# Kernel optimization log

Hardware: AMD Instinct MI355X
Metric: run time of the kernel (lower is better)

The kernel has to match this reference:

```python
import math
import jax
import jax.numpy as jnp
from jax import lax
import numpy as np


D_MODEL = 1024
BATCH = 4
SEQ = 4096
DEPTH = 2
DEC_BATCH = 2
DEC_SEQ = 16384

GRID_W = 64
PLE_DIM = 256
D_FF = 2816
QBLK = 128
NORM_EPS = 1e-6
ROPE_THETA = 10000.0
NEG_INF = -1e30

HA = 8
Q_RANK = 256
KV_RANK = 128
NOPE_A = 64
ROPE_A = 32
V_A = 64
QK_A = NOPE_A + ROPE_A

HD = 64
DIL_PAIRS = ((128, 1), (512, 4), (2048, 16))
N_GROUPS_B = 3
HPG_B = 4
N_HEADS_B = N_GROUPS_B * HPG_B
T5_BUCKETS = 32
T5_MAX_DIST = 1024

HC = 8
KVC = 2
GC = HC // KVC

N_BRANCH = 3
A_COLS = Q_RANK + KV_RANK + ROPE_A
B_COLS = 3 * N_HEADS_B * HD
C_COLS = (HC + 2 * KVC) * HD
IN_COLS = A_COLS + B_COLS + C_COLS


def rmsnorm(x, g):
    xf = x.astype(jnp.float32)
    y = xf * lax.rsqrt(jnp.mean(xf * xf, axis=-1, keepdims=True) + NORM_EPS)
    return (y * g.astype(jnp.float32)).astype(x.dtype)


def swiglu(x, w_in, w_out):
    a, b = jnp.split(x @ w_in, 2, axis=-1)
    return (jax.nn.silu(a) * b) @ w_out


def rope(x, pos):
    half = x.shape[-1] // 2
    freqs = (ROPE_THETA ** (-np.arange(half) / half)).astype(np.float32)
    ang = pos.astype(jnp.float32)[:, None] * jnp.asarray(freqs)[None, :]
    cos = jnp.cos(ang)[:, None, :].astype(x.dtype)
    sin = jnp.sin(ang)[:, None, :].astype(x.dtype)
    x1, x2 = x[..., :half], x[..., half:]
    return jnp.concatenate([x1 * cos - x2 * sin, x1 * sin + x2 * cos], axis=-1)


def dense_attn(q, k, v, scale):
    B, S, Hk, G, dk = q.shape
    nq = S // QBLK
    qb = q.reshape(B, nq, QBLK, Hk, G, dk).transpose(1, 0, 2, 3, 4, 5)

    def one_block(qi):
        s = jnp.einsum('bqhgd,bkhd->bhgqk', qi, k).astype(jnp.float32) * scale
        p = jax.nn.softmax(s, axis=-1).astype(v.dtype)
        return jnp.einsum('bhgqk,bkhd->bqhgd', p, v)

    o = lax.map(one_block, qb)
    return o.transpose(1, 0, 2, 3, 4, 5).reshape(B, S, Hk, G, v.shape[-1])


def t5_bucket(rel):
    nb = T5_BUCKETS // 2
    max_exact = nb // 2
    n = np.abs(rel)
    large = max_exact + (np.log(np.maximum(n, 1) / max_exact) / math.log(T5_MAX_DIST / max_exact) * (nb - max_exact)).astype(np.int32)
    large = np.minimum(large, nb - 1)
    return (rel > 0).astype(np.int32) * nb + np.where(n < max_exact, n, large).astype(np.int32)


def local_attn(q, k, v, bias, R):
    N, L, H, dh = q.shape
    nb = -(-L // R)
    Lp = nb * R
    qp = jnp.pad(q, ((0, 0), (0, Lp - L), (0, 0), (0, 0))).reshape(N, nb, R, H, dh)
    kpad = ((0, 0), (R, Lp - L + R), (0, 0), (0, 0))
    kb = jnp.pad(k, kpad).reshape(N, nb + 2, R, H, dh)
    vb = jnp.pad(v, kpad).reshape(N, nb + 2, R, H, dh)
    kw = jnp.concatenate([kb[:, :-2], kb[:, 1:-1], kb[:, 2:]], axis=2)
    vw = jnp.concatenate([vb[:, :-2], vb[:, 1:-1], vb[:, 2:]], axis=2)
    qpos = np.arange(Lp).reshape(nb, R)[:, :, None]
    kpos = (np.arange(nb)[:, None] * R - R + np.arange(3 * R)[None, :])[:, None, :]
    valid = (np.abs(kpos - qpos) <= R) & (kpos >= 0) & (kpos < L)
    s = jnp.einsum('nbqhd,nbkhd->nbhqk', qp, kw).astype(jnp.float32) * (dh ** -0.5) + bias
    s = jnp.where(jnp.asarray(valid)[None, :, None], s, NEG_INF)
    lse = jax.nn.logsumexp(s, axis=-1)
    p = jnp.exp(s - lse[..., None]).astype(v.dtype)
    o = jnp.einsum('nbhqk,nbkhd->nbqhd', p, vw).reshape(N, Lp, H, dh)[:, :L]
    lse = lse.transpose(0, 1, 3, 2).reshape(N, Lp, H)[:, :L]
    return o, lse


def dilated_group(q, k, v, tab, window, dil):
    B, S, H, dh = q.shape
    R = window // (2 * dil)
    L = S // dil

    def split(t):
        return t.reshape(B, L, dil, H, dh).transpose(0, 2, 1, 3, 4).reshape(B * dil, L, H, dh)

    qi = np.arange(R)[:, None]
    kj = np.arange(3 * R)[None, :]
    bucket = t5_bucket((kj - R - qi) * dil)
    bias = jnp.transpose(tab[bucket], (2, 0, 1)).astype(jnp.float32)
    o, lse = local_attn(split(q), split(k), split(v), bias, R)
    o = o.reshape(B, dil, L, H, dh).transpose(0, 2, 1, 3, 4).reshape(B, S, H, dh)
    lse = lse.reshape(B, dil, L, H).transpose(0, 2, 1, 3).reshape(B, S, H)
    return o, lse


def mla_mixer(a_in, pos, g_cq, g_ckv, w_uq, w_ukv, g_q, g_k):
    B, S, _ = a_in.shape
    c_q = rmsnorm(a_in[..., :Q_RANK], g_cq)
    c_kv = rmsnorm(a_in[..., Q_RANK:Q_RANK + KV_RANK], g_ckv)
    k_rope = a_in[..., Q_RANK + KV_RANK:][:, :, None, :]
    q = (c_q @ w_uq).reshape(B, S, HA, QK_A)
    kv = (c_kv @ w_ukv).reshape(B, S, HA, NOPE_A + V_A)
    q_nope = rmsnorm(q[..., :NOPE_A], g_q[:NOPE_A])
    q_rope = rope(rmsnorm(q[..., NOPE_A:], g_q[NOPE_A:]), pos)
    k_nope = rmsnorm(kv[..., :NOPE_A], g_k[:NOPE_A])
    k_rope = rope(rmsnorm(k_rope, g_k[NOPE_A:]), pos)
    q = jnp.concatenate([q_nope, q_rope], axis=-1)
    k = jnp.concatenate([k_nope, jnp.broadcast_to(k_rope, (B, S, HA, ROPE_A))], axis=-1)
    v = kv[..., NOPE_A:]
    o = dense_attn(q[:, :, :, None, :], k, v, QK_A ** -0.5)
    return o.reshape(B, S, HA * V_A)


def dilated_mixer(b_in, g_q, g_k, rel_bias):
    B, S, _ = b_in.shape
    qkv = b_in.reshape(B, S, 3, N_GROUPS_B, HPG_B, HD)
    q = rmsnorm(qkv[:, :, 0], g_q)
    k = rmsnorm(qkv[:, :, 1], g_k)
    v = qkv[:, :, 2]
    outs = []
    lses = []
    for g, (window, dil) in enumerate(DIL_PAIRS):
        tab = rel_bias[:, g * HPG_B:(g + 1) * HPG_B]
        o, l = dilated_group(q[:, :, g], k[:, :, g], v[:, :, g], tab, window, dil)
        outs.append(o)
        lses.append(l)
    outs = jnp.stack(outs, axis=0)
    lses = jnp.stack(lses, axis=0)
    alpha = jax.nn.softmax(lses, axis=0).astype(outs.dtype)
    o = jnp.sum(alpha[..., None] * outs, axis=0)
    return o.reshape(B, S, HPG_B * HD)


def axial_rope(t, row_pos, col_pos):
    h = t.shape[-1] // 2
    return jnp.concatenate([rope(t[..., :h], row_pos), rope(t[..., h:], col_pos)], axis=-1)


def axial_gqa_mixer(c_in, row_pos, col_pos, g_q, g_k):
    B, S, _ = c_in.shape
    q = c_in[..., :HC * HD].reshape(B, S, HC, HD)
    k = c_in[..., HC * HD:(HC + KVC) * HD].reshape(B, S, KVC, HD)
    v = c_in[..., (HC + KVC) * HD:].reshape(B, S, KVC, HD)
    q = axial_rope(rmsnorm(q, g_q), row_pos, col_pos)
    k = axial_rope(rmsnorm(k, g_k), row_pos, col_pos)
    o = dense_attn(q.reshape(B, S, KVC, GC, HD), k, v, HD ** -0.5)
    return o.reshape(B, S, HC * HD)


def _layer(x, pe, W, i, pos, row_pos, col_pos):
    B, S, _ = x.shape
    x = x + 0.5 * swiglu(rmsnorm(x, W['g_ffn1'][i]), W['w_ffn1_in'][i], W['w_ffn1_out'][i])
    u = rmsnorm(x, W['g_mix'][i])
    proj = u @ W['w_in'][i]
    a_in = proj[..., :A_COLS]
    b_in = proj[..., A_COLS:A_COLS + B_COLS]
    c_in = proj[..., A_COLS + B_COLS:]
    o_a = mla_mixer(a_in, pos, W['g_cq'][i], W['g_ckv'][i], W['w_uq'][i], W['w_ukv'][i], W['g_qa'][i], W['g_ka'][i])
    o_b = dilated_mixer(b_in, W['g_qb'][i], W['g_kb'][i], W['rel_bias'])
    o_c = axial_gqa_mixer(c_in, row_pos, col_pos, W['g_qc'][i], W['g_kc'][i])
    gates = jax.nn.sigmoid(u @ W['w_gate'][i] + W['b_gate'][i]).reshape(B, S, N_BRANCH, D_MODEL)
    merged = (gates[:, :, 0] * (o_a @ W['w_oa'][i])
              + gates[:, :, 1] * (o_b @ W['w_ob'][i])
              + gates[:, :, 2] * (o_c @ W['w_oc'][i]))
    x = x + merged @ W['w_out'][i]
    x = x + 0.5 * swiglu(rmsnorm(x, W['g_ffn2'][i]), W['w_ffn2_in'][i], W['w_ffn2_out'][i])
    g = jax.nn.sigmoid(rmsnorm(x, W['g_ple'][i]) @ W['w_pg'][i])
    return x + g * (pe @ W['w_ple'][i])


def _trunk(x, p, W):
    S = x.shape[1]
    rows = S // GRID_W
    pos = jnp.arange(S, dtype=jnp.int32)
    row_pos = jnp.repeat(jnp.arange(rows, dtype=jnp.int32), GRID_W)
    col_pos = pos % GRID_W
    for i in range(DEPTH):
        x = _layer(x, p[i], W, i, pos, row_pos, col_pos)
    return x


def setup_inputs(seed: int = 0) -> dict:
    key = jax.random.key(seed)
    keys = jax.random.split(key, 32)
    cnt = [0]

    def nk():
        k = keys[cnt[0]]
        cnt[0] += 1
        return k

    def nrm(shape, fan_in):
        return jax.random.normal(nk(), shape, jnp.float32) * (fan_in ** -0.5)

    def gain(shape):
        return 1.0 + 0.05 * jax.random.normal(nk(), shape, jnp.float32)

    L = DEPTH
    return {
        'x_prompt': jax.random.normal(nk(), (BATCH, SEQ, D_MODEL), jnp.float32),
        'x_sample': jax.random.normal(nk(), (DEC_BATCH, DEC_SEQ, D_MODEL), jnp.float32),
        'p_prompt': jax.random.normal(nk(), (DEPTH, BATCH, SEQ, PLE_DIM), jnp.float32),
        'p_sample': jax.random.normal(nk(), (DEPTH, DEC_BATCH, DEC_SEQ, PLE_DIM), jnp.float32),
        'g_ffn1': gain((L, D_MODEL)),
        'w_ffn1_in': nrm((L, D_MODEL, 2 * D_FF), D_MODEL),
        'w_ffn1_out': nrm((L, D_FF, D_MODEL), D_FF),
        'g_mix': gain((L, D_MODEL)),
        'w_in': nrm((L, D_MODEL, IN_COLS), D_MODEL),
        'g_cq': gain((L, Q_RANK)),
        'g_ckv': gain((L, KV_RANK)),
        'w_uq': nrm((L, Q_RANK, HA * QK_A), Q_RANK),
        'w_ukv': nrm((L, KV_RANK, HA * (NOPE_A + V_A)), KV_RANK),
        'g_qa': gain((L, QK_A)),
        'g_ka': gain((L, QK_A)),
        'g_qb': gain((L, HD)),
        'g_kb': gain((L, HD)),
        'rel_bias': 0.5 * jax.random.normal(nk(), (T5_BUCKETS, N_HEADS_B), jnp.float32),
        'g_qc': gain((L, HD)),
        'g_kc': gain((L, HD)),
        'w_gate': nrm((L, D_MODEL, N_BRANCH * D_MODEL), D_MODEL),
        'b_gate': 0.1 * jax.random.normal(nk(), (L, N_BRANCH * D_MODEL), jnp.float32),
        'w_oa': nrm((L, HA * V_A, D_MODEL), HA * V_A),
        'w_ob': nrm((L, HPG_B * HD, D_MODEL), HPG_B * HD),
        'w_oc': nrm((L, HC * HD, D_MODEL), HC * HD),
        'w_out': nrm((L, D_MODEL, D_MODEL), D_MODEL),
        'g_ffn2': gain((L, D_MODEL)),
        'w_ffn2_in': nrm((L, D_MODEL, 2 * D_FF), D_MODEL),
        'w_ffn2_out': nrm((L, D_FF, D_MODEL), D_FF),
        'g_ple': gain((L, D_MODEL)),
        'w_pg': nrm((L, D_MODEL, D_MODEL), D_MODEL),
        'w_ple': nrm((L, PLE_DIM, D_MODEL), PLE_DIM),
    }


def reference(x_prompt, x_sample, p_prompt, p_sample, g_ffn1, w_ffn1_in, w_ffn1_out, g_mix, w_in,
              g_cq, g_ckv, w_uq, w_ukv, g_qa, g_ka, g_qb, g_kb, rel_bias, g_qc, g_kc,
              w_gate, b_gate, w_oa, w_ob, w_oc, w_out, g_ffn2, w_ffn2_in, w_ffn2_out,
              g_ple, w_pg, w_ple):
    W = dict(g_ffn1=g_ffn1, w_ffn1_in=w_ffn1_in, w_ffn1_out=w_ffn1_out, g_mix=g_mix, w_in=w_in,
             g_cq=g_cq, g_ckv=g_ckv, w_uq=w_uq, w_ukv=w_ukv, g_qa=g_qa, g_ka=g_ka,
             g_qb=g_qb, g_kb=g_kb, rel_bias=rel_bias, g_qc=g_qc, g_kc=g_kc,
# ... rest of the reference not shown
```

## Files before the change

### kernel.hip

```cpp
#ifndef DUP
#define DUP -1
#endif
#include <hip/hip_runtime.h>
#include <hip/hip_cooperative_groups.h>
#include <stdint.h>
#include <cstdio>
namespace cg = cooperative_groups;

typedef unsigned short bf16_t;
typedef short bf16x8 __attribute__((ext_vector_type(8)));
typedef float f32x16 __attribute__((ext_vector_type(16)));
typedef float f32x4 __attribute__((ext_vector_type(4)));
typedef float f32x2 __attribute__((ext_vector_type(2)));
typedef unsigned u32x4 __attribute__((ext_vector_type(4)));
typedef unsigned u32x2 __attribute__((ext_vector_type(2)));
typedef __bf16 bf16x2_t __attribute__((ext_vector_type(2)));
#define DI __device__ __forceinline__
#define MFMA(a, b, c) __builtin_amdgcn_mfma_f32_32x32x16_bf16((a), (b), (c), 0, 0, 0)

constexpr int TC = 16384;
constexpr int DM = 1024;
constexpr int DFF = 2816;
constexpr float EPS = 1e-6f;
constexpr float LOG2E = 1.4426950408889634f;
// ... 226 lines not shown

template <int NJ> DI void resid_epilogue(float* __restrict__ x, bf16_t* __restrict__ xb, float* __restrict__ ssn, int mt, int nt, const float* cl, float scale) {
  constexpr int LPR = 16 * NJ, RPP = 256 / LPR, NP = 128 / RPP;
  const int tid = tid_(), c4 = (tid & (LPR - 1)) * 4, r0 = tid / LPR;
#pragma unroll 4
  for (int it = 0; it < NP; ++it) {
    const int row = r0 + RPP * it;
    const f32x4 c = *(const f32x4*)(cl + row * CLD + c4);
    const size_t gi = (size_t)(mt * 128 + row) * DM + nt * (64 * NJ) + c4;
    f32x4 xv = *(const f32x4*)(x + gi);
    xv = xv + scale * c;
    *(f32x4*)(x + gi) = xv;
    u32x2 p; p.x = pk2(xv[0], xv[1]); p.y = pk2(xv[2], xv[3]);
    *(u32x2*)(xb + (size_t)(mt * 128 + row) * LDX + nt * (64 * NJ) + c4) = p;
    float s_ = xv[0] * xv[0] + xv[1] * xv[1] + xv[2] * xv[2] + xv[3] * xv[3];
    if (NJ == 2) s_ += __shfl_xor(s_, 16);
    s_ += __shfl_xor(s_, 8); s_ += __shfl_xor(s_, 4); s_ += __shfl_xor(s_, 2); s_ += __shfl_xor(s_, 1);
    if ((tid & (LPR - 1)) == 0) atomicAdd(ssn + mt * 128 + row, s_);
  }
}

#define XB_TMO      128
#define XB_XCNT(j)  (256  + 64 * (j))
#define XB_XSUB(j)  (1280 + 64 * (j))
#define XB_XGEN(j)  (2304 + 64 * (j))
#define XB_TOP      3328
#define XB_TOPGEN   3392
#define XCD_BAR_WORDS 3456
#define XB_SPIN_CAP (1u << 22)
#define LAS __attribute__((address_space(3)))
DI unsigned xb_ld(unsigned* p)              { return __hip_atomic_load(p, __ATOMIC_RELAXED, __HIP_MEMORY_SCOPE_AGENT); }
DI unsigned xb_add(unsigned* p, unsigned v) { return __hip_atomic_fetch_add(p, v, __ATOMIC_RELAXED, __HIP_MEMORY_SCOPE_AGENT); }
DI unsigned xb_xcc_id() { return (unsigned)__builtin_amdgcn_s_getreg((3 << 11) | 20) & 0xFu; }
#define XB_SPIN(cond, bar) do { unsigned _sp = 0; while (cond) { __builtin_amdgcn_s_sleep(1); \
    if ((++_sp & 255u) == 0u) { if (xb_ld(&(bar)[XB_TMO])) break; if (_sp > XB_SPIN_CAP) { atomicAdd(&(bar)[XB_TMO], 1u); break; } } } } while (0)
struct XcdBarrier { unsigned* bar; unsigned x; volatile LAS unsigned* st; };
DI XcdBarrier xcd_barrier_post(unsigned* bar, volatile LAS unsigned* st) {
  XcdBarrier b; b.bar = bar; b.x = xb_xcc_id(); b.st = st;
  if (threadIdx.x == 0) (void)xb_add(&bar[XB_XCNT(b.x)], 1u);
  return b;
}
DI void xcd_barrier_complete(unsigned* bar, unsigned x, unsigned& nloc, unsigned& nx) {
  const unsigned G = gridDim.x * gridDim.y * gridDim.z;
  unsigned sum, cnt, mine, sp = 0u;
  for (;;) {
    sum = 0u; cnt = 0u; mine = 0u;
#pragma unroll
    for (unsigned j = 0; j < 16; ++j) { const unsigned c = xb_ld(&bar[XB_XCNT(j)]); sum += c; cnt += (c > 0u) ? 1u : 0u; mine = (j == x) ? c : mine; }
    if (sum == G) break;
    __builtin_amdgcn_s_sleep(1);
    if ((++sp & 255u) == 0u) { if (xb_ld(&bar[XB_TMO])) break; if (sp > XB_SPIN_CAP) { atomicAdd(&bar[XB_TMO], 1u); break; } }
  }
  nloc = mine > 0u ? mine : 1u; nx = cnt > 0u ? cnt : 1u;
}
DI void xcd_barrier(const XcdBarrier& b) {
  asm volatile("s_waitcnt vmcnt(0)" ::: "memory");
  __syncthreads();
  if (threadIdx.x == 0) {
    unsigned* bar = b.bar;
    __builtin_amdgcn_s_waitcnt(0);
    unsigned nloc = b.st[0], nx = b.st[1];
    if (nloc == 0u) { xcd_barrier_complete(bar, b.x, nloc, nx); b.st[0] = nloc; b.st[1] = nx; }
    const unsigned old = xb_add(&bar[XB_XSUB(b.x)], 1u);
    const unsigned gen = old / nloc;
    if (old + 1u == (gen + 1u) * nloc) {
      __builtin_amdgcn_fence(__ATOMIC_RELEASE, "agent");
      asm volatile("s_waitcnt vmcnt(0)" ::: "memory");
      const unsigned og = xb_add(&bar[XB_TOP], 1u);
      const unsigned tg = og / nx;
      if (og + 1u == (tg + 1u) * nx) xb_add(&bar[XB_TOPGEN], 1u);
      else XB_SPIN(xb_ld(&bar[XB_TOPGEN]) == tg, bar);
      __builtin_amdgcn_fence(__ATOMIC_ACQUIRE, "agent");
      xb_add(&bar[XB_XGEN(b.x)], 1u);
      asm volatile("s_waitcnt vmcnt(0)" ::: "memory");
    } else {
      XB_SPIN(xb_ld(&bar[XB_XGEN(b.x)]) == gen, bar);
      __builtin_amdgcn_fence(__ATOMIC_ACQUIRE, "agent");
      asm volatile("s_waitcnt vmcnt(0)" ::: "memory");
    }
  }
  __syncthreads();
}

struct Ctx {
  const Params* p;
  int chunk, layer;
  int S, sshift;
  float* x;
  const float* xin;
  const float* pe0; size_t pe_ls;
  char* ws;
  char* lds;
};
DI bf16_t* wsb(const Ctx& c, size_t off) { return (bf16_t*)(c.ws + off); }
DI float* ss_site(const Ctx& c, int layer, int site) { return (float*)(c.ws + OFF_SS) + ((size_t)layer * 6 + site) * TC; }
DI const bf16_t* wgt(const Ctx& c, size_t off) { return (const bf16_t*)(c.ws + OFF_W) + (size_t)c.layer * W_LAYER + off; }
DI const float* inl(const Ctx& c, int idx, size_t per_layer) { return c.p->in[idx] + (size_t)c.layer * per_layer; }

DI void phase_ffn_in(const Ctx& c, const bf16_t* A, size_t woff, int site) {
  const bf16_t* Bt = wgt(c, woff);
  bf16_t* act = wsb(c, OFF_ACT);
  const float* ss = ss_site(c, c.layer, site);
  float* cl = (float*)c.lds; float* rr = (float*)(c.lds + OFF_RR);
  const int tid = tid_();
  const int xcd_ = blockIdx.x & 7, slot_ = blockIdx.x >> 3, nslot_ = gridDim.x >> 3;
  for (int j_ = slot_; j_ < 16 * 44; j_ += nslot_) {
    const int mt = xcd_ * 16 + (j_ & 15), nt = j_ >> 4;
    f32x16 acc[2][2]; zero_acc<2>(acc);
    gemm_mainloop_reg<2>(A + (size_t)mt * 128 * LDX, LDX, Bt + (size_t)nt * 128 * LDX, LDX, DM, acc, c.lds);
    acc_to_lds<2>(acc, cl);
    if (tid < 128) rr[tid] = rsqrtf(ss[mt * 128 + tid] * (1.0f / DM) + EPS);
    __syncthreads();
    const int c4 = (tid & 15) * 4, r0 = tid >> 4;
#pragma unroll 2
    for (int it = 0; it < 8; ++it) {
      const int row = r0 + 16 * it;
      const float r = rr[row];
      const f32x4 a = *(const f32x4*)(cl + row * CLD + c4);
      const f32x4 b = *(const f32x4*)(cl + row * CLD + 64 + c4);
      float o[4];
#pragma unroll
      for (int e = 0; e < 4; ++e) { const float av = a[e] * r, bv = b[e] * r; o[e] = av * sigmoidf_(av) * bv; }
      u32x2 pq; pq.x = pk2(o[0], o[1]); pq.y = pk2(o[2], o[3]);
      *(u32x2*)(act + (size_t)(mt * 128 + row) * LDACT + nt * 64 + c4) = pq;
    }
    __syncthreads();
  }
}

#if DUP == 300
DI void phase_ffn_probe(const Ctx& c, const bf16_t* A, size_t woff, int site) {
  const bf16_t* Bt = wgt(c, woff);
  bf16_t* act = (bf16_t*)(c.ws + OFF_ACT + (size_t)110 * 1024 * 1024);
  const float* ss = ss_site(c, c.layer, site);
  float* cl = (float*)c.lds; float* rr = (float*)(c.lds + OFF_RR);
  const int tid = tid_();
  const int xcd_ = blockIdx.x & 7, slot_ = blockIdx.x >> 3, nslot_ = gridDim.x >> 3;
  for (int j_ = slot_; j_ < 16 * 44; j_ += nslot_) {
    const int mt = xcd_ * 16 + (j_ & 15), nt = j_ >> 4;
    f32x16 acc[2][2]; zero_acc<2>(acc);
    gemm_mainloop_reg<2>(A + (size_t)(mt & 1) * 128 * LDX, LDX, Bt + (size_t)(nt & 1) * 128 * LDX, LDX, DM, acc, c.lds);
    acc_to_lds<2>(acc, cl);
    if (tid < 128) rr[tid] = rsqrtf(ss[mt * 128 + tid] * (1.0f / DM) + EPS);
    __syncthreads();
    const int c4 = (tid & 15) * 4, r0 = tid >> 4;
#pragma unroll 2
    for (int it = 0; it < 8; ++it) {
      const int row = r0 + 16 * it;
      const float r = rr[row];
      const f32x4 a = *(const f32x4*)(cl + row * CLD + c4);
      const f32x4 b = *(const f32x4*)(cl + row * CLD + 64 + c4);
      float o[4];
#pragma unroll
      for (int e = 0; e < 4; ++e) { const float av = a[e] * r, bv = b[e] * r; o[e] = av * sigmoidf_(av) * bv; }
      u32x2 pq; pq.x = pk2(o[0], o[1]); pq.y = pk2(o[2], o[3]);
      *(u32x2*)(act + (size_t)(mt * 128 + row) * LDACT + nt * 64 + c4) = pq;
    }
    __syncthreads();
  }
}
#endif

DI void phase_resid_gemm(const Ctx& c, const bf16_t* A, int K, size_t woff, float scale, float* ssn) {
  const bf16_t* Bt = wgt(c, woff);
  bf16_t* xb = wsb(c, OFF_XB);
  float* cl = (float*)c.lds;
  const int xcd_ = blockIdx.x & 7, slot_ = blockIdx.x >> 3, nslot_ = gridDim.x >> 3;
  for (int j_ = slot_; j_ < 16 * 8; j_ += nslot_) {
    const int mt = xcd_ * 16 + (j_ & 15), nt = j_ >> 4;
    f32x16 acc[2][2]; zero_acc<2>(acc);
    gemm_mainloop_reg<2>(A + (size_t)mt * 128 * (K + PADK), K + PADK, Bt + (size_t)nt * 128 * (K + PADK), K + PADK, K, acc, c.lds);
    acc_to_lds<2>(acc, cl);
    __syncthreads();
    resid_epilogue<2>(c.x, xb, ssn, mt, nt, cl, scale);
    __syncthreads();
  }
}

DI void load_slot(const float* cl, int row, int col0, float (&v)[64]) {
#pragma unroll
  for (int q = 0; q < 16; ++q) { const f32x4 t = *(const f32x4*)(cl + row * CLD + col0 + q * 4); v[4 * q] = t[0]; v[4 * q + 1] = t[1]; v[4 * q + 2] = t[2]; v[4 * q + 3] = t[3]; }
}
template <int N> DI void store_bf16(bf16_t* dst, const float* v) {
#pragma unroll
  for (int q = 0; q < N / 8; ++q) { u32x4 p; p.x = pk2(v[8 * q], v[8 * q + 1]); p.y = pk2(v[8 * q + 2], v[8 * q + 3]); p.z = pk2(v[8 * q + 4], v[8 * q + 5]); p.w = pk2(v[8 * q + 6], v[8 * q + 7]); *(u32x4*)(dst + 8 * q) = p; }
}
template <int N> DI void rmsnorm_inplace(float* v, const float* __restrict__ g) {
  float s = 0.f;
#pragma unroll
  for (int i = 0; i < N; ++i) s += v[i] * v[i];
  const float r = rsqrtf(s * (1.0f / N) + EPS);
#pragma unroll
  for (int i = 0; i < N; ++i) v[i] = v[i] * r * g[i];
}
DI void rope32(float* v, const f32x2* __restrict__ tab  ) {
#pragma unroll
  for (int i = 0; i < 16; ++i) { const f32x2 cs = tab[i]; const float x1 = v[i], x2 = v[i + 16]; v[i] = x1 * cs.x - x2 * cs.y; v[i + 16] = x1 * cs.y + x2 * cs.x; }
}
DI void vt_write(const float* cl, const float* rr, int col0, int u, bf16_t* dst_row  , int dsh, int L, int pos0) {
  const int d = u & 63, th = u >> 6;
  float v[64];
#pragma unroll
  for (int i = 0; i < 64; ++i) v[i] = cl[(th * 64 + i) * CLD + col0 + d] * rr[th * 64 + i];
  const int p0 = pos0 + th * 64;
  if (dsh == 0) {
    store_bf16<64>(dst_row + p0, v);
  } else if (dsh == 2) {
#pragma unroll
    for (int rr_ = 0; rr_ < 4; ++rr_) {
      float t[16];
#pragma unroll
      for (int a = 0; a < 16; ++a) t[a] = v[4 * a + rr_];
      store_bf16<16>(dst_row + rr_ * L + (p0 >> 2), t);
    }
  } else {
#pragma unroll
    for (int rr_ = 0; rr_ < 16; ++rr_) {
      u32x2 p; p.x = pk2(v[rr_], v[16 + rr_]); p.y = pk2(v[32 + rr_], v[48 + rr_]);
      *(u32x2*)(dst_row + rr_ * L + (p0 >> 4)) = p;
    }
  }
}

DI void phase_proj(const Ctx& c) {
  const bf16_t* A = wsb(c, OFF_XB);
  const bf16_t* Bt = wgt(c, W_IN);
  const float* ss = ss_site(c, c.layer, 1);
  float* ss_cq = ss_site(c, c.layer, 4);
  float* ss_ckv = ss_site(c, c.layer, 5);
  float* cl = (float*)c.lds; float* rr = (float*)(c.lds + OFF_RR);
  const f32x2* rope = (const f32x2*)(c.ws + OFF_ROPE);
  const int tid0 = tid_();
  const int S = c.S, sshift = c.sshift;
  const int xcd_ = blockIdx.x & 7, slot_ = blockIdx.x >> 3, nslot_ = gridDim.x >> 3;
  for (int j_ = slot_; j_ < 16 * 28; j_ += nslot_) {
    const int mt = xcd_ * 16 + (j_ & 15), nt = j_ >> 4;
    f32x16 acc[2][2]; zero_acc<2>(acc);
    gemm_mainloop_reg<2>(A + (size_t)mt * 128 * LDX, LDX, Bt + (size_t)nt * 128 * LDX, LDX, DM, acc, c.lds);
    acc_to_lds<2>(acc, cl);
    const int tid = tid_(), half = __builtin_amdgcn_readfirstlane(tid >> 7), u = tid & 127;
    if (tid < 128) rr[tid] = rsqrtf(ss[mt * 128 + tid] * (1.0f / DM) + EPS);
    __syncthreads();
    const int slot = nt * 2 + half, col0 = half * 64;
    const int tl0 = mt * 128, seq = tl0 >> sshift, pos0 = tl0 & (S - 1);
    const bool is_vb = (slot >= 31 && slot < 43), is_vc = (slot == 53 || slot == 54);
    if (is_vb) {
      const int hb = slot - 31, dsh = 2 * (hb >> 2);
      bf16_t* dst = wsb(c, OFF_VTB) + ((size_t)(seq * 12 + hb) * 64 + (u & 63)) * (S + 64);
      vt_write(cl, rr, col0, u, dst, dsh, S >> dsh, pos0);
    } else if (is_vc) {
      const int hv = slot - 53;
      bf16_t* dst = wsb(c, OFF_VTC) + ((size_t)(seq * 2 + hv) * 64 + (u & 63)) * (S + 64);
      vt_write(cl, rr, col0, u, dst, 0, S, pos0);
    } else if (slot < 55) {
      const int row = u, tl = tl0 + row, pos = pos0 + row;
      const float r = rr[row];
      float v[64];
      load_slot(cl, row, col0, v);
#pragma unroll
      for (int i = 0; i < 64; ++i) v[i] *= r;
      if (slot < 6) {
        float s = 0.f;
#pragma unroll
        for (int i = 0; i < 64; ++i) s += v[i] * v[i];
        if (slot < 4) { store_bf16<64>(wsb(c, OFF_CQ) + (size_t)tl * LDCQ + slot * 64, v); atomicAdd(ss_cq + tl, s); }
        else { store_bf16<64>(wsb(c, OFF_CKV) + (size_t)tl * LDCKV + (slot - 4) * 64, v); atomicAdd(ss_ckv + tl, s); }
      } else if (slot == 6) {
        rmsnorm_inplace<32>(v, inl(c, 14, 96) + 64);
        rope32(v, rope + (size_t)pos * 16);
        bf16_t* dst = wsb(c, OFF_KA) + ((size_t)(seq * 8) * S + pos) * 96 + 64;
#pragma unroll
        for (int hh = 0; hh < 8; ++hh) store_bf16<32>(dst + (size_t)hh * S * 96, v);
      } else if (slot < 31) {
        const bool isq = slot < 19;
        const int hb = isq ? slot - 7 : slot - 19, dsh = 2 * (hb >> 2), L = S >> dsh;
        rmsnorm_inplace<64>(v, inl(c, isq ? 15 : 16, 64));
        const int srow = (pos & ((1 << dsh) - 1)) * L + (pos >> dsh);
        bf16_t* dst = wsb(c, isq ? OFF_QB : OFF_KB) + ((size_t)(seq * 12 + hb) * S + srow) * 64;
        store_bf16<64>(dst, v);
      } else {
        const bool isq = slot < 51;
        rmsnorm_inplace<64>(v, inl(c, isq ? 18 : 19, 64));
        bf16_t* dst = isq ? wsb(c, OFF_QC) + ((size_t)(seq * 8 + (slot - 43)) * S + pos) * 64
                          : wsb(c, OFF_KC) + ((size_t)(seq * 2 + (slot - 51)) * S + pos) * 64;
        asm volatile("" ::: "memory");
        rope32(v, rope + (size_t)(pos >> 6) * 16);
        store_bf16<32>(dst, v);
        asm volatile("" ::: "memory");
        rope32(v + 32, rope + (size_t)(pos & 63) * 16);
        store_bf16<32>(dst + 32, v + 32);
      }
    }
    __syncthreads();
  }
}

DI void phase_mlaup(const Ctx& c) {
  const float* ss_cq = ss_site(c, c.layer, 4);
  const float* ss_ckv = ss_site(c, c.layer, 5);
  float* cl = (float*)c.lds; float* rr = (float*)(c.lds + OFF_RR);
  const f32x2* rope = (const f32x2*)(c.ws + OFF_ROPE);
  const int tid0 = tid_();
  const int S = c.S, sshift = c.sshift;
  const int xcd_ = blockIdx.x & 7, slot_ = blockIdx.x >> 3, nslot_ = gridDim.x >> 3;
  for (int j_ = slot_; j_ < 16 * 14; j_ += nslot_) {
    const int mt = xcd_ * 16 + (j_ & 15), nt = j_ >> 4;
    const bool isq = nt < 6;
    f32x16 acc[2][2]; zero_acc<2>(acc);
    if (isq) gemm_mainloop_reg<2>(wsb(c, OFF_CQ) + (size_t)mt * 128 * LDCQ, LDCQ, wgt(c, W_UQ) + (size_t)nt * 128 * LDCQ, LDCQ, 256, acc, c.lds);
    else gemm_mainloop_reg<2>(wsb(c, OFF_CKV) + (size_t)mt * 128 * LDCKV, LDCKV, wgt(c, W_UKV) + (size_t)(nt - 6) * 128 * LDCKV, LDCKV, 128, acc, c.lds);
    acc_to_lds<2>(acc, cl);
    const int tid = tid_(), half = __builtin_amdgcn_readfirstlane(tid >> 7), u = tid & 127;
    if (tid < 128) rr[tid] = isq ? rsqrtf(ss_cq[mt * 128 + tid] * (1.0f / 256) + EPS) : rsqrtf(ss_ckv[mt * 128 + tid] * (1.0f / 128) + EPS);
    __syncthreads();
    const int col0 = half * 64;
    const int tl0 = mt * 128, seq = tl0 >> sshift, pos0 = tl0 & (S - 1);
    if (!isq && nt >= 10) {
      const int hv = (nt - 10) * 2 + half;
// ... 243 lines not shown
    const bool more1 = (i + 1 < nt), more2 = (i + 2 < nt);
    if (more2) GLK_((i + 2) * 64);
    if (more1) GLV_((i + 1) * 64);
    float mx = sc[0][0];
#pragma unroll
    for (int r = 1; r < 16; ++r) mx = fmaxf(mx, sc[0][r]);
#pragma unroll
    for (int r = 0; r < 16; ++r) mx = fmaxf(mx, sc[1][r]);
    mx = fmaxf(mx, __shfl_xor(mx, 32));
    if (__builtin_amdgcn_ballot_w64(mx > m + th) != 0) {
      const float mn = fmaxf(m, mx);
      const float alpha = __builtin_amdgcn_exp2f((m - mn) * cc);
      m = mn; l *= alpha;
#pragma unroll
      for (int r = 0; r < 16; ++r) { o[0][r] *= alpha; o[1][r] *= alpha; }
    }
    const char* kn = kbase + ((i + 1) & 1) * KST;
    f32x16 sn[2];
#pragma unroll
    for (int a = 0; a < 2; ++a)
#pragma unroll
      for (int r = 0; r < 16; ++r) sn[a][r] = 0.f;
#pragma unroll
    for (int ks = 0; ks < NKS; ++ks) {
      const bf16x8 k0 = *(const bf16x8*)(kn + k_rd + ks * 32);
      const bf16x8 k1 = *(const bf16x8*)(kn + k_rd + 32 * KROW + ks * 32);
      sn[0] = MFMA(k0, qf[ks], sn[0]);
      sn[1] = MFMA(k1, qf[ks], sn[1]);
    }
    const float mc = -m * cc;
    float ls = 0.f;
    bf16x8 pf[4];
#pragma unroll
    for (int a = 0; a < 2; ++a) {
#pragma unroll
      for (int r = 0; r < 16; ++r) { const float pv = __builtin_amdgcn_exp2f(fmaf(sc[a][r], cc, mc)); sc[a][r] = pv; ls += pv; }
#pragma unroll
      for (int s2 = 0; s2 < 2; ++s2) {
        u32x4 pk;
        pk.x = pk2(sc[a][8 * s2 + 0], sc[a][8 * s2 + 1]);
        pk.y = pk2(sc[a][8 * s2 + 2], sc[a][8 * s2 + 3]);
        pk.z = pk2(sc[a][8 * s2 + 4], sc[a][8 * s2 + 5]);
        pk.w = pk2(sc[a][8 * s2 + 6], sc[a][8 * s2 + 7]);
        pf[a * 2 + s2] = __builtin_bit_cast(bf16x8, pk);
      }
    }
    l += ls;
    const char* vs = vbase + (i & 1) * VST;
#pragma unroll
    for (int ks = 0; ks < 4; ++ks) {
      const bf16x8 v0 = *(const bf16x8*)(vs + v_rd + ks * 32);
      const bf16x8 v1 = *(const bf16x8*)(vs + v_rd + 32 * LROW + ks * 32);
      o[0] = MFMA(v0, pf[ks], o[0]);
      o[1] = MFMA(v1, pf[ks], o[1]);
    }
    if (more2) LSK_(kbase + (i & 1) * KST);
    if (more1) LSV_(vbase + ((i + 1) & 1) * VST);
    __syncthreads();
    sc[0] = sn[0]; sc[1] = sn[1];
  }
#undef GLK_
#undef GLV_
#undef LSK_
#undef LSV_
  const float lt = l + __shfl_xor(l, 32);
  const float inv = 1.0f / lt;
  bf16_t* orow = out + (size_t)(w * 32 + ql) * out_rs;
#pragma unroll
  for (int dt = 0; dt < 2; ++dt)
#pragma unroll
    for (int g = 0; g < 4; ++g) {
      u32x2 p; p.x = pk2(o[dt][4 * g] * inv, o[dt][4 * g + 1] * inv); p.y = pk2(o[dt][4 * g + 2] * inv, o[dt][4 * g + 3] * inv);
      *(u32x2*)(orow + dt * 32 + 8 * g + 4 * h) = p;
    }
}

constexpr bool ATT_PIPE = false;
constexpr int AQT = 2;
constexpr int QBLK = 128 * AQT;
DI void phase_attn(const Ctx& c) {
  const int S = c.S, nseq = TC / S, nqb = S / QBLK;
  const int n_mla = nseq * 8 * nqb, n_gqa = n_mla, n_dil = nseq * 12 * nqb;
  const float* bias = (const float*)(c.ws + OFF_BIAS);
  for (int item = blockIdx.x; item < n_mla + n_gqa + n_dil; item += gridDim.x) {
    if (item < n_mla) {
      const int hh = item & 7, rest = item >> 3, seq = rest / nqb, qb = rest - seq * nqb;
      const size_t hs = (size_t)(seq * 8 + hh) * S;
      if (ATT_PIPE) attn_dense<96>(wsb(c, OFF_QA) + (hs + qb * QBLK) * 96, wsb(c, OFF_KA) + hs * 96, wsb(c, OFF_VTA) + (size_t)(seq * 8 + hh) * 64 * (S + 64), S + 64,
                     S, 0.10206207261596577f * LOG2E, wsb(c, OFF_OA) + ((size_t)seq * S + qb * QBLK) * LDO + hh * 64, LDO, c.lds);
      else attn_item<96, false, AQT>(wsb(c, OFF_QA) + (hs + qb * QBLK) * 96, wsb(c, OFF_KA) + hs * 96, wsb(c, OFF_VTA) + (size_t)(seq * 8 + hh) * 64 * (S + 64), S + 64,
                     0, S, 0, nullptr, 0.10206207261596577f * LOG2E, wsb(c, OFF_OA) + ((size_t)seq * S + qb * QBLK) * LDO + hh * 64, LDO, nullptr, 0, c.lds);
    } else if (item < n_mla + n_gqa) {
      const int i2 = item - n_mla;
      const int hq = i2 & 7, rest = i2 >> 3, seq = rest / nqb, qb = rest - seq * nqb;
      const size_t hs = (size_t)(seq * 8 + hq) * S, ks = (size_t)(seq * 2 + (hq >> 2)) * S;
      if (ATT_PIPE) attn_dense<64>(wsb(c, OFF_QC) + (hs + qb * QBLK) * 64, wsb(c, OFF_KC) + ks * 64, wsb(c, OFF_VTC) + (size_t)(seq * 2 + (hq >> 2)) * 64 * (S + 64), S + 64,
                     S, 0.125f * LOG2E, wsb(c, OFF_OC) + ((size_t)seq * S + qb * QBLK) * LDO + hq * 64, LDO, c.lds);
      else attn_item<64, false, AQT>(wsb(c, OFF_QC) + (hs + qb * QBLK) * 64, wsb(c, OFF_KC) + ks * 64, wsb(c, OFF_VTC) + (size_t)(seq * 2 + (hq >> 2)) * 64 * (S + 64), S + 64,
                     0, S, 0, nullptr, 0.125f * LOG2E, wsb(c, OFF_OC) + ((size_t)seq * S + qb * QBLK) * LDO + hq * 64, LDO, nullptr, 0, c.lds);
    } else {
      const int i2 = item - n_mla - n_gqa;
      const int hb = i2 % 12, rest = i2 / 12, seq = rest / nqb, blk = rest - seq * nqb;
      const int dsh = 2 * (hb >> 2), L = S >> dsh, dil = 1 << dsh;
      const int srow0 = blk * QBLK, rr = srow0 / L, l0 = srow0 - rr * L;
      const size_t hs = (size_t)(seq * 12 + hb) * S;
      int kb = l0 - 64; if (kb < 0) kb = 0;
      int ke = l0 + QBLK + 64; if (ke > L) ke = L;
      const size_t tok0 = (size_t)seq * S + (size_t)l0 * dil + rr;
      attn_item<64, true, AQT>(wsb(c, OFF_QB) + (hs + srow0) * 64, wsb(c, OFF_KB) + (hs + (size_t)rr * L) * 64, wsb(c, OFF_VTB) + (size_t)(seq * 12 + hb) * 64 * (S + 64) + (size_t)rr * L, S + 64,
                          kb, ke, l0, bias + hb * 132, 0.125f * LOG2E,
                          wsb(c, OFF_OBG) + tok0 * 768 + hb * 64, (size_t)dil * 768, (float*)(c.ws + OFF_LSE) + tok0 * 12 + hb, dil * 12, c.lds);
    }
    __syncthreads();
  }
}

DI void phase_combine(const Ctx& c) {
  const bf16_t* obg = wsb(c, OFF_OBG);
  const float* lse = (const float*)(c.ws + OFF_LSE);
  bf16_t* ob = wsb(c, OFF_OB);
  const int total = TC * 4 * 8;
  for (int idx = blockIdx.x * NTHREADS + tid_(); idx < total; idx += gridDim.x * NTHREADS) {
    const int d8 = idx & 7, j = (idx >> 3) & 3, tl = idx >> 5;
    const float l0 = lse[tl * 12 + j], l1 = lse[tl * 12 + 4 + j], l2 = lse[tl * 12 + 8 + j];
    const float mx = fmaxf(l0, fmaxf(l1, l2));
    float w0 = __expf(l0 - mx), w1 = __expf(l1 - mx), w2 = __expf(l2 - mx);
    const float inv = 1.0f / (w0 + w1 + w2);
    w0 *= inv; w1 *= inv; w2 *= inv;
    const u32x4 a = *(const u32x4*)(obg + (size_t)tl * 768 + j * 64 + d8 * 8);
    const u32x4 b = *(const u32x4*)(obg + (size_t)tl * 768 + (4 + j) * 64 + d8 * 8);
    const u32x4 d = *(const u32x4*)(obg + (size_t)tl * 768 + (8 + j) * 64 + d8 * 8);
    u32x4 r;
#pragma unroll
    for (int e = 0; e < 4; ++e) {
      const float lo = w0 * __uint_as_float(a[e] << 16) + w1 * __uint_as_float(b[e] << 16) + w2 * __uint_as_float(d[e] << 16);
      const float hi = w0 * __uint_as_float(a[e] & 0xffff0000u) + w1 * __uint_as_float(b[e] & 0xffff0000u) + w2 * __uint_as_float(d[e] & 0xffff0000u);
      r[e] = pk2(lo, hi);
    }
    *(u32x4*)(ob + (size_t)tl * LDOB + j * 64 + d8 * 8) = r;
  }
}

DI void phase_merge(const Ctx& c) {
  const bf16_t* xb = wsb(c, OFF_XB);
  const float* ss = ss_site(c, c.layer, 1);
  const float* bgate = inl(c, 21, 3072);
  bf16_t* mrg = wsb(c, OFF_MRG);
  float* cl = (float*)c.lds; float* rr = (float*)(c.lds + OFF_RR);
  const int xcd_ = blockIdx.x & 7, slot_ = blockIdx.x >> 3, nslot_ = gridDim.x >> 3;
  for (int j_ = slot_; j_ < 16 * 8; j_ += nslot_) {
    const int mt = xcd_ * 16 + (j_ & 15), nt = j_ >> 4;
    __syncthreads();
    { const int t0 = tid_(); if (t0 < 128) rr[t0] = rsqrtf(ss[mt * 128 + t0] * (1.0f / DM) + EPS); }
    f32x16 macc[2][2]; zero_acc<2>(macc);
#pragma unroll 1
    for (int k = 0; k < 3; ++k) {
      unsigned gp[2][2][8];
      {
        f32x16 gacc[2][2]; zero_acc<2>(gacc);
        gemm_mainloop_glds<2>(xb + (size_t)mt * 128 * LDX, LDX, wgt(c, W_GATE) + (size_t)(k * 1024 + nt * 128) * LDX, LDX, DM, gacc, c.lds);
        const int tid = tid_(), lane = tid & 63, w = tid >> 6, wm = w >> 1, wn = w & 1, h = lane >> 5, cc = lane & 31;
#pragma unroll
        for (int j = 0; j < 2; ++j) {
          const float bv = bgate[k * 1024 + nt * 128 + wn * 64 + j * 32 + cc];
#pragma unroll
          for (int i = 0; i < 2; ++i)
#pragma unroll
            for (int r2 = 0; r2 < 8; ++r2) {
              const int ra = 2 * r2, rb = 2 * r2 + 1;
              const float r_a = rr[wm * 64 + i * 32 + (ra & 3) + 8 * (ra >> 2) + 4 * h];
              const float r_b = rr[wm * 64 + i * 32 + (rb & 3) + 8 * (rb >> 2) + 4 * h];
              gp[i][j][r2] = pk2(sigmoidf_(gacc[i][j][ra] * r_a + bv), sigmoidf_(gacc[i][j][rb] * r_b + bv));
            }
        }
      }
      {
        f32x16 acc[2][2]; zero_acc<2>(acc);
        const int Kk = (k == 1) ? 256 : 512;
        const bf16_t* Ao = wsb(c, k == 0 ? OFF_OA : (k == 1 ? OFF_OB : OFF_OC));
        const bf16_t* Wo = wgt(c, k == 0 ? W_OA : (k == 1 ? W_OB : W_OC));
        gemm_mainloop_glds<2>(Ao + (size_t)mt * 128 * (Kk + PADK), Kk + PADK, Wo + (size_t)nt * 128 * (Kk + PADK), Kk + PADK, Kk, acc, c.lds);
#pragma unroll
        for (int i = 0; i < 2; ++i)
#pragma unroll
          for (int j = 0; j < 2; ++j)
#pragma unroll
            for (int r2 = 0; r2 < 8; ++r2) {
              const unsigned g2 = gp[i][j][r2];
              macc[i][j][2 * r2] += __uint_as_float(g2 << 16) * acc[i][j][2 * r2];
              macc[i][j][2 * r2 + 1] += __uint_as_float(g2 & 0xffff0000u) * acc[i][j][2 * r2 + 1];
            }
      }
    }
    acc_to_lds<2>(macc, cl);
    __syncthreads();
    const int tid = tid_();
    const int c4 = (tid & 31) * 4, r0 = tid >> 5;
#pragma unroll 4
    for (int it = 0; it < 16; ++it) {
      const int row = r0 + 8 * it;
      const f32x4 v = *(const f32x4*)(cl + row * CLD + c4);
      u32x2 p; p.x = pk2(v[0], v[1]); p.y = pk2(v[2], v[3]);
      *(u32x2*)(mrg + (size_t)(mt * 128 + row) * LDX + nt * 128 + c4) = p;
    }
    __syncthreads();
  }
}

DI void phase_ple(const Ctx& c) {
  const bf16_t* xb = wsb(c, OFF_XB);
  const float* ss = ss_site(c, c.layer, 3);
  float* ssn = ss_site(c, c.layer + 1, 0);
  const bf16_t* peb = wsb(c, OFF_PEB) + (size_t)c.layer * TC * LDPE;
  float* cl = (float*)c.lds; float* rr = (float*)(c.lds + OFF_RR);
  const int tid = tid_(), lane = tid & 63, w = tid >> 6, wm = w >> 1, h = lane >> 5;
  const int xcd_ = blockIdx.x & 7, slot_ = blockIdx.x >> 3, nslot_ = gridDim.x >> 3;
  for (int j_ = slot_; j_ < 16 * 8; j_ += nslot_) {
    const int mt = xcd_ * 16 + (j_ & 15), nt = j_ >> 4;
    if (tid < 128) rr[tid] = rsqrtf(ss[mt * 128 + tid] * (1.0f / DM) + EPS);
    unsigned gp[2][2][8];
    {
      f32x16 g[2][2]; zero_acc<2>(g);
      gemm_mainloop_glds<2>(xb + (size_t)mt * 128 * LDX, LDX, wgt(c, W_PG) + (size_t)nt * 128 * LDX, LDX, DM, g, c.lds);
#pragma unroll
      for (int i = 0; i < 2; ++i)
#pragma unroll
        for (int j = 0; j < 2; ++j)
#pragma unroll
          for (int r2 = 0; r2 < 8; ++r2) {
            const int ra = 2 * r2, rb = 2 * r2 + 1;
            const float r_a = rr[wm * 64 + i * 32 + (ra & 3) + 8 * (ra >> 2) + 4 * h];
            const float r_b = rr[wm * 64 + i * 32 + (rb & 3) + 8 * (rb >> 2) + 4 * h];
            gp[i][j][r2] = pk2(sigmoidf_(g[i][j][ra] * r_a), sigmoidf_(g[i][j][rb] * r_b));
          }
    }
    f32x16 acc[2][2]; zero_acc<2>(acc);
    gemm_mainloop_glds<2>(peb + (size_t)mt * 128 * LDPE, LDPE, wgt(c, W_PLE) + (size_t)nt * 128 * LDPE, LDPE, 256, acc, c.lds);
#pragma unroll
    for (int i = 0; i < 2; ++i)
#pragma unroll
      for (int j = 0; j < 2; ++j)
#pragma unroll
        for (int r2 = 0; r2 < 8; ++r2) {
          const unsigned g2 = gp[i][j][r2];
          acc[i][j][2 * r2] *= __uint_as_float(g2 << 16);
          acc[i][j][2 * r2 + 1] *= __uint_as_float(g2 & 0xffff0000u);
        }
    acc_to_lds<2>(acc, cl);
    __syncthreads();
    resid_epilogue<2>(c.x, wsb(c, OFF_XB2), ssn, mt, nt, cl, 1.0f);
    __syncthreads();
  }
}

DI void phase_prologue(const Params& p, char* lds) {
  float* tl = (float*)lds;
  bf16_t* W = (bf16_t*)(p.ws + OFF_W);
  int rot = 0;
  for (int L = 0; L < 2; ++L) {
    bf16_t* wl = W + (size_t)L * W_LAYER;
    transpose_mat(p.in[5] + (size_t)L * 1024 * 5632, 5632, wl + W_FFN1_IN, 5632, 1024, p.in[4] + L * 1024, 1, tl, rot); rot += 88 * 16;
    transpose_mat(p.in[6] + (size_t)L * 2816 * 1024, 1024, wl + W_FFN1_OUT, 1024, 2816, nullptr, 0, tl, rot); rot += 16 * 44;
    transpose_mat(p.in[8] + (size_t)L * 1024 * 3488, 3488, wl + W_IN, 3584, 1024, p.in[7] + L * 1024, 2, tl, rot); rot += 56 * 16;
    transpose_mat(p.in[20] + (size_t)L * 1024 * 3072, 3072, wl + W_GATE, 3072, 1024, p.in[7] + L * 1024, 0, tl, rot); rot += 48 * 16;
    transpose_mat(p.in[11] + (size_t)L * 256 * 768, 768, wl + W_UQ, 768, 256, p.in[9] + L * 256, 3, tl, rot); rot += 12 * 4;
    transpose_mat(p.in[12] + (size_t)L * 128 * 1024, 1024, wl + W_UKV, 1024, 128, p.in[10] + L * 128, 4, tl, rot); rot += 16 * 2;
    transpose_mat(p.in[22] + (size_t)L * 512 * 1024, 1024, wl + W_OA, 1024, 512, nullptr, 0, tl, rot); rot += 16 * 8;
    transpose_mat(p.in[23] + (size_t)L * 256 * 1024, 1024, wl + W_OB, 1024, 256, nullptr, 0, tl, rot); rot += 16 * 4;
    transpose_mat(p.in[24] + (size_t)L * 512 * 1024, 1024, wl + W_OC, 1024, 512, nullptr, 0, tl, rot); rot += 16 * 8;
    transpose_mat(p.in[25] + (size_t)L * 1024 * 1024, 1024, wl + W_OUT, 1024, 1024, nullptr, 0, tl, rot); rot += 16 * 16;
    transpose_mat(p.in[27] + (size_t)L * 1024 * 5632, 5632, wl + W_FFN2_IN, 5632, 1024, p.in[26] + L * 1024, 1, tl, rot); rot += 88 * 16;
    transpose_mat(p.in[28] + (size_t)L * 2816 * 1024, 1024, wl + W_FFN2_OUT, 1024, 2816, nullptr, 0, tl, rot); rot += 16 * 44;
    transpose_mat(p.in[30] + (size_t)L * 1024 * 1024, 1024, wl + W_PG, 1024, 1024, p.in[29] + L * 1024, 0, tl, rot); rot += 16 * 16;
    transpose_mat(p.in[31] + (size_t)L * 256 * 1024, 1024, wl + W_PLE, 1024, 256, nullptr, 0, tl, rot); rot += 16 * 4;
  }
  const int gtid = blockIdx.x * NTHREADS + tid_(), gn = gridDim.x * NTHREADS;
  f32x2* rope = (f32x2*)(p.ws + OFF_ROPE);
  for (int idx = gtid; idx < 16384 * 16; idx += gn) {
    const int pos = idx >> 4, i = idx & 15;
    const float freq = (float)pow(10000.0, -(double)i / 16.0);
    const float ang = (float)pos * freq;
    f32x2 cs; cs.x = (float)cos((double)ang); cs.y = (float)sin((double)ang);
    rope[idx] = cs;
  }
  float* bias = (float*)(p.ws + OFF_BIAS);
  for (int idx = gtid; idx < 12 * 129; idx += gn) {
    const int hb = idx / 129, jj = idx - hb * 129;
    const int dil = 1 << (2 * (hb >> 2));
    const int rel = (jj - 64) * dil;
    const int n = rel < 0 ? -rel : rel;
    int b;
    if (n < 8) b = n;
    else { int lg = 8 + (int)(log((double)n / 8.0) / log(128.0) * 8.0); if (lg > 15) lg = 15; b = lg; }
    if (rel > 0) b += 16;
    bias[hb * 132 + jj] = p.in[17][b * 12 + hb] * LOG2E;
  }
}

DI void phase_init(const Ctx& c) {
  const int tid = tid_(), lane = tid & 63;
  const int gw = blockIdx.x * 4 + (tid >> 6), nw = gridDim.x * 4;
  bf16_t* xb = wsb(c, OFF_XB);
  float* ss0 = ss_site(c, 0, 0);
  for (int row = gw; row < TC; row += nw) {
    float s = 0.f;
#pragma unroll
    for (int i = 0; i < 4; ++i) {
      const size_t gi = (size_t)row * DM + i * 256 + lane * 4;
      const f32x4 v = *(const f32x4*)(c.xin + gi);
      *(f32x4*)(c.x + gi) = v;
      u32x2 p; p.x = pk2(v[0], v[1]); p.y = pk2(v[2], v[3]);
      *(u32x2*)(xb + (size_t)row * LDX + i * 256 + lane * 4) = p;
      s += v[0] * v[0] + v[1] * v[1] + v[2] * v[2] + v[3] * v[3];
    }
#pragma unroll
    for (int o = 32; o >= 1; o >>= 1) s += __shfl_xor(s, o);
    if (lane == 0) ss0[row] = s;
  }
  const int gtid = blockIdx.x * NTHREADS + tid, gn = gridDim.x * NTHREADS;
  float* ssall = (float*)(c.ws + OFF_SS);
  for (int idx = gtid + TC; idx < 3 * 6 * TC; idx += gn) ssall[idx] = 0.f;
  bf16_t* peb = wsb(c, OFF_PEB);
  for (int idx = gtid; idx < 2 * TC * 64; idx += gn) {
    const int L = idx / (TC * 64), r = idx - L * (TC * 64);
    const f32x4 v = *(const f32x4*)(c.pe0 + (size_t)L * c.pe_ls + (size_t)r * 4);
    u32x2 p; p.x = pk2(v[0], v[1]); p.y = pk2(v[2], v[3]);
    *(u32x2*)(peb + ((size_t)L * TC + (r >> 6)) * LDPE + (r & 63) * 4) = p;
  }
}

#ifndef ONLY
#define ONLY -1
#endif
#define PH(n) (ONLY < 0 || ONLY == (n))
#if DUP == 200
#define GSYNC() do { xcd_barrier(xb); xcd_barrier(xb); } while (0)
#else
#define GSYNC() xcd_barrier(xb)
#endif
#define REP(n) for (int rep_ = 0; rep_ < ((DUP == (n) || (DUP == 100 && ((n) == 2 || (n) == 10))) ? 2 : 1); ++rep_)
__global__ void __launch_bounds__(NTHREADS, 2) mega_kernel(Params p) {
  extern __shared__ __attribute__((aligned(16))) char lds[];
  cg::grid_group grid = cg::this_grid();
  volatile LAS unsigned* xst = (volatile LAS unsigned*)(lds + OFF_RR + 512);
  if (threadIdx.x == 0) { xst[0] = 0u; xst[1] = 0u; }
  __syncthreads();
  const XcdBarrier xb = xcd_barrier_post((unsigned*)(p.ws + OFF_BAR), xst);
  REP(0) { if (PH(0)) phase_prologue(p, lds); grid.sync(); }
  for (int chunk = 0; chunk < 3; ++chunk) {
    Ctx c;
    c.p = &p; c.chunk = chunk; c.layer = 0; c.ws = p.ws; c.lds = lds;
    c.S = chunk == 0 ? 4096 : 16384; c.sshift = chunk == 0 ? 12 : 14;
    c.x = p.out + (size_t)chunk * TC * DM;
    c.xin = chunk == 0 ? p.in[0] : p.in[1] + (size_t)(chunk - 1) * TC * DM;
    c.pe0 = chunk == 0 ? p.in[2] : p.in[3] + (size_t)(chunk - 1) * TC * 256;
    c.pe_ls = chunk == 0 ? (size_t)TC * 256 : (size_t)2 * TC * 256;
    REP(1) { if (PH(1)) phase_init(c); GSYNC(); }
#pragma unroll 1
    for (int layer = 0; layer < 2; ++layer) {
      c.layer = layer;
      REP(2) { if (PH(2)) phase_ffn_in(c, wsb(c, layer == 0 ? OFF_XB : OFF_XB2), W_FFN1_IN, 0); GSYNC(); }
#if DUP == 300
      { phase_ffn_probe(c, wsb(c, layer == 0 ? OFF_XB : OFF_XB2), W_FFN1_IN, 0); GSYNC(); }
#endif
      REP(3) { if (PH(3)) phase_resid_gemm(c, wsb(c, OFF_ACT), DFF, W_FFN1_OUT, 0.5f, ss_site(c, layer, 1)); GSYNC(); }
      REP(4) { if (PH(4)) phase_proj(c); GSYNC(); }
      REP(5) { if (PH(5)) phase_mlaup(c); GSYNC(); }
      REP(6) { if (PH(6)) phase_attn(c); GSYNC(); }
      REP(7) { if (PH(7)) phase_combine(c); GSYNC(); }
      REP(8) { if (PH(8)) phase_merge(c); GSYNC(); }
      REP(9) { if (PH(9)) phase_resid_gemm(c, wsb(c, OFF_MRG), DM, W_OUT, 1.0f, ss_site(c, layer, 2)); GSYNC(); }
      REP(10) { if (PH(10)) phase_ffn_in(c, wsb(c, OFF_XB), W_FFN2_IN, 2); GSYNC(); }
      REP(11) { if (PH(11)) phase_resid_gemm(c, wsb(c, OFF_ACT), DFF, W_FFN2_OUT, 0.5f, ss_site(c, layer, 3)); GSYNC(); }
      REP(12) { if (PH(12)) phase_ple(c); GSYNC(); }
    }
  }
}

extern "C" void kernel_launch(void* const* d_in, const int* in_sizes, int n_in, void* d_out, int out_size, void* d_ws, size_t ws_size, hipStream_t stream) {
  static int grid_blocks = 0;
  if (!grid_blocks) {
    int dev = 0, cus = 0, per_cu = 0;
    hipGetDevice(&dev);
    hipDeviceGetAttribute(&cus, hipDeviceAttributeMultiprocessorCount, dev);
    hipFuncSetAttribute((const void*)mega_kernel, hipFuncAttributeMaxDynamicSharedMemorySize, LDS_BYTES);
    hipOccupancyMaxActiveBlocksPerMultiprocessor(&per_cu, mega_kernel, NTHREADS, LDS_BYTES);
    if (per_cu > 2) per_cu = 2;
    if (per_cu < 1) per_cu = 1;
    grid_blocks = cus * per_cu;
  }
  Params p{};
  for (int i = 0; i < 32; ++i) p.in[i] = (const float*)d_in[i];
  p.out = (float*)d_out;
  p.ws = (char*)d_ws;
  hipMemsetAsync((char*)d_ws + OFF_BAR, 0, 16384, stream);
  void* args[] = {&p};
  hipError_t e = hipLaunchCooperativeKernel((const void*)mega_kernel, dim3(grid_blocks), dim3(NTHREADS), args, LDS_BYTES, stream);
  if (e != hipSuccess) fprintf(stderr, "cooperative launch failed: %s (grid %d)\n", hipGetErrorString(e), grid_blocks);
}
```

Measured before the change: 15.72 ms.

## Use per-XCD atomic work counters for dynamic tile scheduling in GEMM and attention

```diff
diff --git a/kernel.hip b/kernel.hip
--- a/kernel.hip
+++ b/kernel.hip
@@ -332,6 +332,16 @@
   __syncthreads();
 }
 
+constexpr int CTR_ATTN = 3520, CTR_FFN = 3584, CTR_PROJ = 3840;
+DI int grab_next(unsigned* ctr, char* lds) {
+  volatile int* nx = (volatile int*)(lds + OFF_RR + 528);
+  if (tid_() == 0) *nx = (int)__hip_atomic_fetch_add(ctr, 1u, __ATOMIC_RELAXED, __HIP_MEMORY_SCOPE_AGENT);
+  __syncthreads();
+  const int v = __builtin_amdgcn_readfirstlane(*nx);
+  __syncthreads();
+  return v;
+}
+
 struct Ctx {
   const Params* p;
   int chunk, layer;
@@ -353,8 +363,11 @@
   const float* ss = ss_site(c, c.layer, site);
   float* cl = (float*)c.lds; float* rr = (float*)(c.lds + OFF_RR);
   const int tid = tid_();
-  const int xcd_ = blockIdx.x & 7, slot_ = blockIdx.x >> 3, nslot_ = gridDim.x >> 3;
-  for (int j_ = slot_; j_ < 16 * 44; j_ += nslot_) {
+  const int xcd_ = blockIdx.x & 7;
+  unsigned* ctr = (unsigned*)(c.ws + OFF_BAR) + CTR_FFN + ((c.chunk * 2 + c.layer) * 2 + (site == 2 ? 1 : 0)) * 8 + xcd_;
+  for (;;) {
+    const int j_ = grab_next(ctr, c.lds);
+    if (j_ >= 16 * 44) break;
     const int mt = xcd_ * 16 + (j_ & 15), nt = j_ >> 4;
     f32x16 acc[2][2]; zero_acc<2>(acc);
     gemm_mainloop_reg<2>(A + (size_t)mt * 128 * LDX, LDX, Bt + (size_t)nt * 128 * LDX, LDX, DM, acc, c.lds);
@@ -472,18 +485,21 @@
   }
 }
 
-DI void phase_proj(const Ctx& c) {
+DI void phase_proj(const Ctx& c, bool dummy_ss = false) {
   const bf16_t* A = wsb(c, OFF_XB);
   const bf16_t* Bt = wgt(c, W_IN);
   const float* ss = ss_site(c, c.layer, 1);
-  float* ss_cq = ss_site(c, c.layer, 4);
-  float* ss_ckv = ss_site(c, c.layer, 5);
+  float* ss_cq = ss_site(c, dummy_ss ? 2 : c.layer, 4);
+  float* ss_ckv = ss_site(c, dummy_ss ? 2 : c.layer, 5);
   float* cl = (float*)c.lds; float* rr = (float*)(c.lds + OFF_RR);
   const f32x2* rope = (const f32x2*)(c.ws + OFF_ROPE);
   const int tid0 = tid_();
   const int S = c.S, sshift = c.sshift;
-  const int xcd_ = blockIdx.x & 7, slot_ = blockIdx.x >> 3, nslot_ = gridDim.x >> 3;
-  for (int j_ = slot_; j_ < 16 * 28; j_ += nslot_) {
+  const int xcd_ = blockIdx.x & 7;
+  unsigned* ctr = (unsigned*)(c.ws + OFF_BAR) + CTR_PROJ + (c.chunk * 2 + c.layer + (dummy_ss ? 6 : 0)) * 8 + xcd_;
+  for (;;) {
+    const int j_ = grab_next(ctr, c.lds);
+    if (j_ >= 16 * 28) break;
     const int mt = xcd_ * 16 + (j_ & 15), nt = j_ >> 4;
     f32x16 acc[2][2]; zero_acc<2>(acc);
     gemm_mainloop_reg<2>(A + (size_t)mt * 128 * LDX, LDX, Bt + (size_t)nt * 128 * LDX, LDX, DM, acc, c.lds);
@@ -893,7 +909,13 @@
   const int S = c.S, nseq = TC / S, nqb = S / QBLK;
   const int n_mla = nseq * 8 * nqb, n_gqa = n_mla, n_dil = nseq * 12 * nqb;
   const float* bias = (const float*)(c.ws + OFF_BIAS);
-  for (int item = blockIdx.x; item < n_mla + n_gqa + n_dil; item += gridDim.x) {
+  const int xcd_ = blockIdx.x & 7;
+  unsigned* ctr = (unsigned*)(c.ws + OFF_BAR) + CTR_ATTN + (c.chunk * 2 + c.layer) * 8 + xcd_;
+  const int n_per_xcd = (n_mla + n_gqa + n_dil) >> 3;
+  for (;;) {
+    const int jg = grab_next(ctr, c.lds);
+    if (jg >= n_per_xcd) break;
+    const int item = jg * 8 + xcd_;
     if (item < n_mla) {
       const int hh = item & 7, rest = item >> 3, seq = rest / nqb, qb = rest - seq * nqb;
       const size_t hs = (size_t)(seq * 8 + hh) * S;
@@ -1018,10 +1040,10 @@
   }
 }
 
-DI void phase_ple(const Ctx& c) {
+DI void phase_ple(const Ctx& c, bool probe = false) {
   const bf16_t* xb = wsb(c, OFF_XB);
   const float* ss = ss_site(c, c.layer, 3);
-  float* ssn = ss_site(c, c.layer + 1, 0);
+  float* ssn = probe ? ss_site(c, 2, 5) : ss_site(c, c.layer + 1, 0);
   const bf16_t* peb = wsb(c, OFF_PEB) + (size_t)c.layer * TC * LDPE;
   float* cl = (float*)c.lds; float* rr = (float*)(c.lds + OFF_RR);
   const int tid = tid_(), lane = tid & 63, w = tid >> 6, wm = w >> 1, h = lane >> 5;
@@ -1059,7 +1081,7 @@
         }
     acc_to_lds<2>(acc, cl);
     __syncthreads();
-    resid_epilogue<2>(c.x, wsb(c, OFF_XB2), ssn, mt, nt, cl, 1.0f);
+    resid_epilogue<2>(c.x, wsb(c, OFF_XB2), ssn, mt, nt, cl, probe ? 0.0f : 1.0f);
     __syncthreads();
   }
 }
@@ -1175,15 +1197,27 @@
       { phase_ffn_probe(c, wsb(c, layer == 0 ? OFF_XB : OFF_XB2), W_FFN1_IN, 0); GSYNC(); }
 #endif
       REP(3) { if (PH(3)) phase_resid_gemm(c, wsb(c, OFF_ACT), DFF, W_FFN1_OUT, 0.5f, ss_site(c, layer, 1)); GSYNC(); }
+#if DUP == 303
+      { phase_resid_gemm(c, wsb(c, OFF_ACT), DFF, W_FFN1_OUT, 0.0f, ss_site(c, 2, 5)); GSYNC(); }
+#endif
       REP(4) { if (PH(4)) phase_proj(c); GSYNC(); }
+#if DUP == 304
+      { phase_proj(c, true); GSYNC(); }
+#endif
       REP(5) { if (PH(5)) phase_mlaup(c); GSYNC(); }
       REP(6) { if (PH(6)) phase_attn(c); GSYNC(); }
       REP(7) { if (PH(7)) phase_combine(c); GSYNC(); }
       REP(8) { if (PH(8)) phase_merge(c); GSYNC(); }
       REP(9) { if (PH(9)) phase_resid_gemm(c, wsb(c, OFF_MRG), DM, W_OUT, 1.0f, ss_site(c, layer, 2)); GSYNC(); }
+#if DUP == 305
+      { phase_resid_gemm(c, wsb(c, OFF_MRG), DM, W_OUT, 0.0f, ss_site(c, 2, 5)); GSYNC(); }
+#endif
       REP(10) { if (PH(10)) phase_ffn_in(c, wsb(c, OFF_XB), W_FFN2_IN, 2); GSYNC(); }
       REP(11) { if (PH(11)) phase_resid_gemm(c, wsb(c, OFF_ACT), DFF, W_FFN2_OUT, 0.5f, ss_site(c, layer, 3)); GSYNC(); }
       REP(12) { if (PH(12)) phase_ple(c); GSYNC(); }
+#if DUP == 306
+      { phase_ple(c, true); GSYNC(); }
+#endif
     }
   }
 }
```

Result: no change. 15.63 ms (-0.6%).
